# Optimization experiments

Measured on AMD Instinct MI355X. Metric: run time of the kernel, lower is better.

Reference implementation:

```python
import math
import jax
import jax.numpy as jnp
from jax import lax

D_MODEL = 1024
BATCH = 32
SEQ = 2048
DEPTH = 4

GRID_W = 64
CTX_LEN = 256

N_MIXERS = 3
N_A_LAYERS = (DEPTH + 2) // N_MIXERS
N_B_LAYERS = (DEPTH + 1) // N_MIXERS
N_C_LAYERS = DEPTH // N_MIXERS

BLOCK = 128
WINDOW = 128
BAND = BLOCK + 2 * WINDOW

A_HEAD_DIM = 64
A_HEADS = D_MODEL // A_HEAD_DIM
A_KV_HEADS = A_HEADS // 4
A_GROUP = A_HEADS // A_KV_HEADS
A_Q_DIM = A_HEADS * A_HEAD_DIM
A_KV_DIM = A_KV_HEADS * A_HEAD_DIM
A_QKV_DIM = A_Q_DIM + 2 * A_KV_DIM

CHUNK = 128
B_WIDTH = D_MODEL
B_GROUPS = 8
B_GROUP_W = B_WIDTH // B_GROUPS

C_HEAD_DIM = 128
C_HEADS = D_MODEL // C_HEAD_DIM
C_KV_HEADS = C_HEADS // 2
C_GROUP = C_HEADS // C_KV_HEADS
C_Q_DIM = C_HEADS * C_HEAD_DIM
C_KV_DIM = C_KV_HEADS * C_HEAD_DIM
C_QKV_DIM = C_Q_DIM + 2 * C_KV_DIM

FFN_HIDDEN = int(math.ceil(8 * D_MODEL / 3 / 256)) * 256

ROPE_THETA = 10000.0
RMS_EPS = 1e-6
LN_EPS = 1e-5
NEG_INF = -1e30


def rmsnorm(x, g):
    xf = x.astype(jnp.float32)
    y = xf * lax.rsqrt(jnp.mean(xf * xf, axis=-1, keepdims=True) + RMS_EPS)
    return (y * g.astype(jnp.float32)).astype(x.dtype)


def layernorm(x, g, b):
    xf = x.astype(jnp.float32)
    mu = jnp.mean(xf, axis=-1, keepdims=True)
    var = jnp.mean(jnp.square(xf - mu), axis=-1, keepdims=True)
    y = (xf - mu) * lax.rsqrt(var + LN_EPS)
    return (y * g.astype(jnp.float32) + b.astype(jnp.float32)).astype(x.dtype)


def modulate(h, shift, scale):
    return h * (1 + scale) + shift


def axial_rope_tables(n_tokens, head_dim):
    rows = n_tokens // GRID_W
    row_pos = jnp.repeat(jnp.arange(rows, dtype=jnp.float32), GRID_W)
    col_pos = jnp.tile(jnp.arange(GRID_W, dtype=jnp.float32), rows)
    n_freq = head_dim // 4
    inv_freq = ROPE_THETA ** (-jnp.arange(n_freq, dtype=jnp.float32) / n_freq)
    angles = jnp.concatenate([row_pos[:, None] * inv_freq, col_pos[:, None] * inv_freq], axis=-1)
    return jnp.cos(angles), jnp.sin(angles)


def apply_rope(x, cos, sin):
    xf = x.astype(jnp.float32)
    x1, x2 = jnp.split(xf, 2, axis=-1)
    c = cos[None, :, None, :]
    s = sin[None, :, None, :]
    return jnp.concatenate([x1 * c - x2 * s, x2 * c + x1 * s], axis=-1).astype(x.dtype)


def joint_softmax_attend(logit_parts, value_parts, sink=None):
    sizes = [p.shape[-1] for p in logit_parts]
    logits = jnp.concatenate([p.astype(jnp.float32) for p in logit_parts], axis=-1)
    if sink is not None:
        sink_col = jnp.broadcast_to(sink.astype(jnp.float32)[None, :, :, None, None], logits.shape[:-1] + (1,))
        logits = jnp.concatenate([logits, sink_col], axis=-1)
    probs = jax.nn.softmax(logits, axis=-1)
    out = None
    offset = 0
    for size, v in zip(sizes, value_parts):
        p = probs[..., offset:offset + size].astype(v.dtype)
        term = jnp.einsum('bhgqk,bkhd->bqhgd', p, v)
        out = term if out is None else out + term
        offset += size
    return out


def window_sink_mixer(h_lat, h_ctx, w_qkv, w_o, sink, cos, sin, ctx_out):
    bsz, n, _ = h_lat.shape
    n_ctx = h_ctx.shape[1]
    nb = n // BLOCK
    scale = A_HEAD_DIM ** -0.5
    q, k, v = jnp.split(h_lat @ w_qkv, [A_Q_DIM, A_Q_DIM + A_KV_DIM], axis=-1)
    q = apply_rope(q.reshape(bsz, n, A_HEADS, A_HEAD_DIM), cos, sin) * scale
    k = apply_rope(k.reshape(bsz, n, A_KV_HEADS, A_HEAD_DIM), cos, sin)
    v = v.reshape(bsz, n, A_KV_HEADS, A_HEAD_DIM)
    k_c, v_c = jnp.split(h_ctx @ w_qkv[:, A_Q_DIM:], 2, axis=-1)
    k_c = k_c.reshape(bsz, n_ctx, A_KV_HEADS, A_HEAD_DIM)
    v_c = v_c.reshape(bsz, n_ctx, A_KV_HEADS, A_HEAD_DIM)
    sink_g = sink.reshape(A_KV_HEADS, A_GROUP)

    qb = jnp.moveaxis(q.reshape(bsz, nb, BLOCK, A_KV_HEADS, A_GROUP, A_HEAD_DIM), 1, 0)
    pad = ((0, 0), (WINDOW, WINDOW), (0, 0), (0, 0))
    kp = jnp.pad(k, pad)
    vp = jnp.pad(v, pad)

    def attend_block(args):
        q_blk, blk = args
        start = blk * BLOCK
        k_band = lax.dynamic_slice_in_dim(kp, start, BAND, axis=1)
        v_band = lax.dynamic_slice_in_dim(vp, start, BAND, axis=1)
        qpos = start + jnp.arange(BLOCK)
        kpos = start - WINDOW + jnp.arange(BAND)
        mask = (jnp.abs(qpos[:, None] - kpos[None, :]) <= WINDOW) & (kpos[None, :] >= 0) & (kpos[None, :] < n)
        s_band = jnp.einsum('bqhgd,bkhd->bhgqk', q_blk, k_band).astype(jnp.float32)
        s_band = jnp.where(mask, s_band, NEG_INF)
        s_ctx = jnp.einsum('bqhgd,bkhd->bhgqk', q_blk, k_c)
        return joint_softmax_attend([s_band, s_ctx], [v_band, v_c], sink_g)

    o = lax.map(attend_block, (qb, jnp.arange(nb)))
    y_lat = jnp.moveaxis(o, 0, 1).reshape(bsz, n, A_Q_DIM) @ w_o
    y_ctx = None
    if ctx_out:
        q_c = (h_ctx @ w_qkv[:, :A_Q_DIM]).reshape(bsz, n_ctx, A_KV_HEADS, A_GROUP, A_HEAD_DIM) * scale
        s_cc = jnp.einsum('bqhgd,bkhd->bhgqk', q_c, k_c)
        y_ctx = joint_softmax_attend([s_cc], [v_c], sink_g).reshape(bsz, n_ctx, A_Q_DIM) @ w_o
    return y_lat, y_ctx


def chunk_gmlp(h, w_in, b_in, ln_g, ln_b, w_s, b_s, w_o):
    bsz, n, _ = h.shape
    z = jax.nn.gelu(h @ w_in + b_in, approximate=False)
    u, v = jnp.split(z, 2, axis=-1)
    v = layernorm(v, ln_g, ln_b).reshape(bsz, n // CHUNK, CHUNK, B_GROUPS, B_GROUP_W)
    mixed = jnp.einsum('gpq,bnqgc->bnpgc', w_s, v) + b_s.T[None, None, :, :, None]
    return (u * mixed.reshape(bsz, n, B_WIDTH)) @ w_o


def chunk_gmlp_mixer(h_lat, h_ctx, w_in, b_in, ln_g, ln_b, w_s, b_s, w_o, ctx_out):
    y_lat = chunk_gmlp(h_lat, w_in, b_in, ln_g, ln_b, w_s, b_s, w_o)
    y_ctx = chunk_gmlp(h_ctx, w_in, b_in, ln_g, ln_b, w_s, b_s, w_o) if ctx_out else None
    return y_lat, y_ctx


def global_qknorm_mixer(h_lat, h_ctx, w_qkv, w_o, q_g, k_g, cos, sin, ctx_out):
    bsz, n, _ = h_lat.shape
    n_ctx = h_ctx.shape[1]
    nb = n // BLOCK
    scale = C_HEAD_DIM ** -0.5
    q, k, v = jnp.split(h_lat @ w_qkv, [C_Q_DIM, C_Q_DIM + C_KV_DIM], axis=-1)
    q = apply_rope(rmsnorm(q.reshape(bsz, n, C_HEADS, C_HEAD_DIM), q_g), cos, sin) * scale
    k = apply_rope(rmsnorm(k.reshape(bsz, n, C_KV_HEADS, C_HEAD_DIM), k_g), cos, sin)
    v = v.reshape(bsz, n, C_KV_HEADS, C_HEAD_DIM)
    k_c, v_c = jnp.split(h_ctx @ w_qkv[:, C_Q_DIM:], 2, axis=-1)
    k_c = rmsnorm(k_c.reshape(bsz, n_ctx, C_KV_HEADS, C_HEAD_DIM), k_g)
    v_c = v_c.reshape(bsz, n_ctx, C_KV_HEADS, C_HEAD_DIM)

    qb = jnp.moveaxis(q.reshape(bsz, nb, BLOCK, C_KV_HEADS, C_GROUP, C_HEAD_DIM), 1, 0)

    def attend_block(q_blk):
        s_lat = jnp.einsum('bqhgd,bkhd->bhgqk', q_blk, k)
        s_ctx = jnp.einsum('bqhgd,bkhd->bhgqk', q_blk, k_c)
        return joint_softmax_attend([s_lat, s_ctx], [v, v_c])

    o = lax.map(attend_block, qb)
    y_lat = jnp.moveaxis(o, 0, 1).reshape(bsz, n, C_Q_DIM) @ w_o
    y_ctx = None
    if ctx_out:
        q_c = rmsnorm((h_ctx @ w_qkv[:, :C_Q_DIM]).reshape(bsz, n_ctx, C_HEADS, C_HEAD_DIM), q_g) * scale
        q_c = q_c.reshape(bsz, n_ctx, C_KV_HEADS, C_GROUP, C_HEAD_DIM)
        s_cc = jnp.einsum('bqhgd,bkhd->bhgqk', q_c, k_c)
        y_ctx = joint_softmax_attend([s_cc], [v_c]).reshape(bsz, n_ctx, C_Q_DIM) @ w_o
    return y_lat, y_ctx


def swiglu(h, w_in, w_out):
    gate, up = jnp.split(h @ w_in, 2, axis=-1)
    return (jax.nn.silu(gate) * up) @ w_out


def setup_inputs(seed: int = 0) -> dict:
    key = jax.random.key(seed)
    ks = jax.random.split(key, 24)

    def nrm(k, shape, scale):
        return jax.random.normal(k, shape, jnp.float32) * scale

    d = D_MODEL
    return {
        'x': nrm(ks[0], (BATCH, SEQ, d), 1.0),
        'c': nrm(ks[1], (BATCH, d), 1.0),
        'ctx': nrm(ks[2], (BATCH, CTX_LEN, d), 1.0),
        'c_ctx': nrm(ks[3], (d,), 1.0),
        'ada_w': nrm(ks[4], (DEPTH, d, 6 * d), 0.5 * d ** -0.5),
        'ada_b': nrm(ks[5], (DEPTH, 6 * d), 0.01),
        'norm_g': 1.0 + nrm(ks[6], (DEPTH, 4, d), 0.01),
        'ffn_w_in': nrm(ks[7], (DEPTH, d, 2 * FFN_HIDDEN), d ** -0.5),
        'ffn_w_out': nrm(ks[8], (DEPTH, FFN_HIDDEN, d), FFN_HIDDEN ** -0.5),
        'a_w_qkv': nrm(ks[9], (N_A_LAYERS, d, A_QKV_DIM), d ** -0.5),
        'a_w_o': nrm(ks[10], (N_A_LAYERS, A_Q_DIM, d), A_Q_DIM ** -0.5),
        'a_sink': nrm(ks[11], (N_A_LAYERS, A_HEADS), 0.5),
        'b_w_in': nrm(ks[12], (N_B_LAYERS, d, 2 * B_WIDTH), d ** -0.5),
        'b_b_in': nrm(ks[13], (N_B_LAYERS, 2 * B_WIDTH), 0.01),
        'b_ln_g': 1.0 + nrm(ks[14], (N_B_LAYERS, B_WIDTH), 0.01),
        'b_ln_b': nrm(ks[15], (N_B_LAYERS, B_WIDTH), 0.01),
        'b_w_s': nrm(ks[16], (N_B_LAYERS, B_GROUPS, CHUNK, CHUNK), CHUNK ** -0.5),
        'b_b_s': 1.0 + nrm(ks[17], (N_B_LAYERS, B_GROUPS, CHUNK), 0.02),
        'b_w_o': nrm(ks[18], (N_B_LAYERS, B_WIDTH, d), B_WIDTH ** -0.5),
        'c_w_qkv': nrm(ks[19], (N_C_LAYERS, d, C_QKV_DIM), d ** -0.5),
        'c_w_o': nrm(ks[20], (N_C_LAYERS, C_Q_DIM, d), C_Q_DIM ** -0.5),
        'c_q_g': 1.0 + nrm(ks[21], (N_C_LAYERS, C_HEAD_DIM), 0.01),
        'c_k_g': 1.0 + nrm(ks[22], (N_C_LAYERS, C_HEAD_DIM), 0.01),
    }


def reference(x, c, ctx, c_ctx, ada_w, ada_b, norm_g, ffn_w_in, ffn_w_out,
              a_w_qkv, a_w_o, a_sink,
              b_w_in, b_b_in, b_ln_g, b_ln_b, b_w_s, b_b_s, b_w_o,
              c_w_qkv, c_w_o, c_q_g, c_k_g):
    n = x.shape[1]
    cos_a, sin_a = axial_rope_tables(n, A_HEAD_DIM)
    cos_c, sin_c = axial_rope_tables(n, C_HEAD_DIM)
    silu_c = jax.nn.silu(c)
    silu_cc = jax.nn.silu(c_ctx)
    ctx_s = ctx
    for i in range(DEPTH):
        ctx_out = i < DEPTH - 1
        kind = i % N_MIXERS
        j = i // N_MIXERS
        mod_l = silu_c @ ada_w[i] + ada_b[i]
        mod_c = silu_cc @ ada_w[i] + ada_b[i]
        sh_ml, sc_ml, g_ml, sh_fl, sc_fl, g_fl = [m[:, None, :] for m in jnp.split(mod_l, 6, axis=-1)]
        sh_mc, sc_mc, g_mc, sh_fc, sc_fc, g_fc = jnp.split(mod_c, 6, axis=-1)

# ... rest of the reference not shown
```

## Files before the change

kernel.hip:

```cpp
#include <hip/hip_runtime.h>
#include <hip/hip_cooperative_groups.h>
#include <cstdio>
#include <cstdint>
namespace cg = cooperative_groups;
namespace pg8 {
#define PG8_LAS __attribute__((address_space(3)))
typedef unsigned short bf16_t;
typedef short bf16x8 __attribute__((ext_vector_type(8)));
typedef float f32x4 __attribute__((ext_vector_type(4)));
typedef unsigned u32x4 __attribute__((ext_vector_type(4)));
constexpr int BM = 256, BK = 64, HALF = 128, HTB = HALF * BK * 2  , STAGE_BYTES = 8 * HTB, NXCD = 8, WGM = 8;

__host__ __device__ __forceinline__ int lds_byte(int r, int c) { const int st = (r >> 4) * 2 + (c >> 5), rr = r & 15, cc = c & 31, ob = rr * 64 + cc * 2; return st * 1024 + (ob ^ (((ob >> 9) & 1) << 5)); }
__host__ __device__ __forceinline__ void stage_rc(int b, int& R, int& C) { const int st = b / 1024, sb = b % 1024, swz = sb ^ (((sb >> 9) & 1) << 5); R = (st >> 1) * 16 + swz / 64; C = (st & 1) * 32 + (swz % 64) / 2; }
__host__ __device__ __forceinline__ int perm32(int rho) { const int n = rho >> 4, i = rho & 15; return 8 * (i >> 2) + 4 * n + (i & 3); }

struct Unit { int pm, pn; };
struct Gemm { const bf16_t* A; const bf16_t* Bt; int M, N, K; };

struct StaticOrder {
    int nM, nN, nwg, G, c;
    __host__ __device__ void init(int M, int N, int G_, int c_) { nM = M / BM; nN = N / BM; nwg = nM * nN; G = G_; c = c_; }
    __host__ __device__ bool next(int i, Unit& u) const {
        const long L = (long)i * G + c; if (L >= nwg) return false;
// ... 148 lines not shown
    PG8_WAIT_V(0);
    if constexpr (!ALIGN_EPI) { if (wr == 0) PG8_BAR; }
    PG8_BAR;
    if constexpr (Epi::AFTER_DRAIN) { E.fused(acc, cur, wr, wc, fr, fq, lds, wid, lane); S.done(cur); }
#undef PG8_SA
#undef PG8_SB
#undef PG8_STAGE
#undef PG8_LDA
#undef PG8_LDB
#undef PG8_MMA
#undef PG8_WAIT_V
#undef PG8_WAIT_L
#undef PG8_BAR
#undef PG8_SCHED
}
}
namespace pg8 {
struct EpiSwiglu {
    static constexpr bool PERM = true, AFTER_DRAIN = false;
    bf16_t* O; int ldc;
    __device__ __forceinline__ void operator()(const f32x4 (&acc)[2][2][4][2], const Unit& u, int wr, int wc, int fr, int fq) const {
        const int row0 = u.pm * BM + wr * 64 + fr; const int col0 = u.pn * HALF + wc * 32 + 8 * fq;
#pragma unroll
        for (int ai = 0; ai < 2; ++ai)
#pragma unroll
            for (int m = 0; m < 4; ++m) { bf16_t* rowp = O + (size_t)(row0 + ai * HALF + m * 16) * ldc + col0;
                float o[8];
#pragma unroll
                for (int n = 0; n < 2; ++n)
#pragma unroll
                    for (int e = 0; e < 4; ++e) { const float g = acc[ai][0][m][n][e], up = acc[ai][1][m][n][e];
                        o[n * 4 + e] = g * __builtin_amdgcn_rcpf(1.0f + __expf(-g)) * up; }
                u32x4 w; w.x = cvt_pk_bf16(o[0], o[1]); w.y = cvt_pk_bf16(o[2], o[3]); w.z = cvt_pk_bf16(o[4], o[5]); w.w = cvt_pk_bf16(o[6], o[7]);
                *(u32x4*)rowp = w; }
    }
};
}

constexpr int DM = 1024, NBATCH = 32, SEQ = 2048, CTXL = 256, MLAT = NBATCH * SEQ, MCTX = NBATCH * CTXL, MTOT = MLAT + MCTX, FFH = 2816, DEPTH = 4;
constexpr int NMODROW = 33, MODW = 6 * DM;
constexpr int LDS_BYTES = 147456;
constexpr size_t MiB = 1u << 20;
constexpr size_t OFF_MODP = 0;
constexpr size_t OFF_MODS = 26 * MiB;
constexpr size_t OFF_ROPE = 30 * MiB;
constexpr size_t OFF_WS = 32 * MiB;
constexpr size_t OFF_W = 33 * MiB;
constexpr size_t W_FI = 0, W_FO = 44 * MiB, W_AQ = 66 * MiB, W_AO = 72 * MiB, W_BI = 76 * MiB, W_BO = 80 * MiB, W_CQ = 82 * MiB, W_CO = 86 * MiB;
constexpr size_t OFF_XC = 121 * MiB;
constexpr size_t OFF_H = 153 * MiB;
constexpr size_t OFF_Y = 297 * MiB;
constexpr size_t OFF_BIG = 441 * MiB;
constexpr size_t OFF_O = OFF_BIG + 288 * MiB;
constexpr size_t WS_END = OFF_BIG + 432 * MiB;

typedef unsigned short bf16;
typedef short bf16x8 __attribute__((ext_vector_type(8)));
typedef short s16x4 __attribute__((ext_vector_type(4)));
typedef float f32x16 __attribute__((ext_vector_type(16)));
typedef float f32x4 __attribute__((ext_vector_type(4)));
typedef float f32x2 __attribute__((ext_vector_type(2)));
typedef unsigned u32x4 __attribute__((ext_vector_type(4)));
typedef unsigned u32x2 __attribute__((ext_vector_type(2)));
#define LAS __attribute__((address_space(3)))

__device__ __forceinline__ unsigned cvtpk(float lo, float hi) { unsigned r; asm volatile("v_cvt_pk_bf16_f32 %0, %1, %2" : "=v"(r) : "v"(lo), "v"(hi)); return r; }
__device__ __forceinline__ float bf2f(short s) { return __uint_as_float(((unsigned)(unsigned short)s) << 16); }
__device__ __forceinline__ float bflo(unsigned w) { return __uint_as_float(w << 16); }
__device__ __forceinline__ float bfhi(unsigned w) { return __uint_as_float(w & 0xffff0000u); }
__device__ __forceinline__ float wave_sum(float v) {
#pragma unroll
    for (int o = 1; o < 64; o <<= 1) v += __shfl_xor(v, o);
    return v;
}

namespace att {
#define SBAR() __builtin_amdgcn_sched_barrier(0)
__device__ __forceinline__ int crow(int r, int hi) { return (r & 3) + 8 * (r >> 2) + 4 * hi; }
template <int DH> __device__ __forceinline__ int kswz(int row, int colB) { return row * (DH * 2) + (colB ^ ((row & 7) << 4)); }
template <int DH> __device__ __forceinline__ int v_st(int k, int c) { const int kk = (k & ~0xC) | ((k & 4) << 1) | ((k & 8) >> 1); return ((kk >> 3) * (DH / 32) + (c >> 5)) * 512 + ((kk & 7) * 32 + (c & 31)) * 2; }
__device__ __forceinline__ int v_rd_base(int lane) { return ((lane & 3) << 3) | (((lane >> 2) & 3) << 6) | (((lane >> 4) & 1) << 5) | (((lane >> 5) & 1) << 8); }
template <int DH> constexpr int v_rd_off(int d0, int ks, int half) { return d0 * 512 + ks * (DH / 32) * 1024 + half * (DH / 32) * 512; }
template <int OFF> __device__ __forceinline__ s16x4 tr_read(int vb) { s16x4 r; asm volatile("ds_read_b64_tr_b16 %0, %1 offset:%2" : "=&v"(r) : "v"(vb), "i"(OFF) : "memory"); return r; }
template <int DH, int D0> __device__ __forceinline__ void pv_one(f32x16& od, int vb, bf16x8 pa0, bf16x8 pa1, bf16x8 pa2, bf16x8 pa3) {
  const s16x4 l0 = tr_read<v_rd_off<DH>(D0, 0, 0)>(vb), h0 = tr_read<v_rd_off<DH>(D0, 0, 1)>(vb), l1 = tr_read<v_rd_off<DH>(D0, 1, 0)>(vb), h1 = tr_read<v_rd_off<DH>(D0, 1, 1)>(vb);
  const s16x4 l2 = tr_read<v_rd_off<DH>(D0, 2, 0)>(vb), h2 = tr_read<v_rd_off<DH>(D0, 2, 1)>(vb), l3 = tr_read<v_rd_off<DH>(D0, 3, 0)>(vb), h3 = tr_read<v_rd_off<DH>(D0, 3, 1)>(vb);
  asm volatile("s_waitcnt lgkmcnt(0)" ::: "memory"); SBAR();
#define PK(L, H) (bf16x8){L[0], L[1], L[2], L[3], H[0], H[1], H[2], H[3]}
  od = __builtin_amdgcn_mfma_f32_32x32x16_bf16(pa0, PK(l0, h0), od, 0, 0, 0);
  od = __builtin_amdgcn_mfma_f32_32x32x16_bf16(pa1, PK(l1, h1), od, 0, 0, 0);
  od = __builtin_amdgcn_mfma_f32_32x32x16_bf16(pa2, PK(l2, h2), od, 0, 0, 0);
  od = __builtin_amdgcn_mfma_f32_32x32x16_bf16(pa3, PK(l3, h3), od, 0, 0, 0);
#undef PK
}
template <int DH> __device__ __forceinline__ void pv_all(f32x16* o, int vb, bf16x8 pa0, bf16x8 pa1, bf16x8 pa2, bf16x8 pa3) {
  pv_one<DH, 0>(o[0], vb, pa0, pa1, pa2, pa3); pv_one<DH, 1>(o[1], vb, pa0, pa1, pa2, pa3);
  if constexpr (DH == 128) { pv_one<DH, 2>(o[2], vb, pa0, pa1, pa2, pa3); pv_one<DH, 3>(o[3], vb, pa0, pa1, pa2, pa3); }
}
template <int DH> struct SC { static constexpr float SCALE = DH == 128 ? 0.088388347648318440f : 0.125f; static constexpr float C = SCALE * 1.4426950408889634f; static constexpr float THRS = 8.f / SCALE; };
template <int DH> __device__ __forceinline__ void partialSM(f32x16& p0, f32x16& p1, float& m_reg, float& mn, float& alpha) {
  constexpr float C = SC<DH>::C;
  float pmax = p0[0];
#pragma unroll
  for (int r = 1; r < 16; ++r) pmax = fmaxf(pmax, p0[r]);
#pragma unroll
  for (int r = 0; r < 16; ++r) pmax = fmaxf(pmax, p1[r]);
  { auto rr = __builtin_amdgcn_permlane32_swap(__float_as_uint(pmax), __float_as_uint(pmax), false, false);
// ... 171 lines not shown
#pragma unroll
    for (int i = 0; i < 32; ++i) tv[i] = W[(size_t)(k0 + 2 * i + (lane >> 5)) * N + n0 + (lane & 31)];
#pragma unroll
    for (int i = 0; i < 32; ++i) scr[(2 * i + (lane >> 5)) * 33 + (lane & 31)] = tv[i];
    asm volatile("s_waitcnt lgkmcnt(0)" ::: "memory");
    const int c = lane & 7;
#pragma unroll
    for (int j = 0; j < 4; ++j) { const int n = (lane >> 3) + 8 * j; const LAS float* s = scr + (8 * c) * 33 + n;
        u32x4 o; o.x = cvtpk(s[0 * 33], s[1 * 33]); o.y = cvtpk(s[2 * 33], s[3 * 33]); o.z = cvtpk(s[4 * 33], s[5 * 33]); o.w = cvtpk(s[6 * 33], s[7 * 33]);
        *(u32x4*)(WT + (size_t)(drow0 + n) * K + k0 + 8 * c) = o; }
    asm volatile("s_waitcnt lgkmcnt(0)" ::: "memory");
}
__device__ __forceinline__ int ffn_in_row(int n0) { return n0 < FFH ? 256 * (n0 >> 7) + (n0 & 127) : 256 * ((n0 - FFH) >> 7) + 128 + ((n0 - FFH) & 127); }

struct RowJob { const float* xin; const bf16* y; float* xout; bf16* h; const float* gate; const float* sh; const float* sc; };
template <int NR, bool HASY, bool HASH>
__device__ __forceinline__ void combine_rows(const RowJob (&J)[NR], const float* npost, const float* npre, int lane, float gmul) {
    f32x4 xv[NR][4]; u32x2 yv[NR][4];
#pragma unroll
    for (int q = 0; q < NR; ++q)
#pragma unroll
        for (int j = 0; j < 4; ++j) { xv[q][j] = ((const f32x4*)J[q].xin)[lane + 64 * j]; if constexpr (HASY) yv[q][j] = ((const u32x2*)J[q].y)[lane + 64 * j]; }
    if constexpr (HASY) {
        float rstd[NR];
#pragma unroll
        for (int q = 0; q < NR; ++q) { float ss = 0.f;
#pragma unroll
            for (int j = 0; j < 4; ++j) { const float a = bflo(yv[q][j].x), b = bfhi(yv[q][j].x), c = bflo(yv[q][j].y), d = bfhi(yv[q][j].y); ss += (a * a + b * b) + (c * c + d * d); }
            rstd[q] = rsqrtf(wave_sum(ss) * (1.0f / DM) + 1e-6f) * gmul; }
#pragma unroll
        for (int j = 0; j < 4; ++j) { const f32x4 n4 = ((const f32x4*)npost)[lane + 64 * j];
#pragma unroll
            for (int q = 0; q < NR; ++q) { const f32x4 g4 = ((const f32x4*)J[q].gate)[lane + 64 * j];
                const f32x4 yf = {bflo(yv[q][j].x), bfhi(yv[q][j].x), bflo(yv[q][j].y), bfhi(yv[q][j].y)};
                xv[q][j] = xv[q][j] + g4 * (yf * rstd[q] * n4);
                ((f32x4*)J[q].xout)[lane + 64 * j] = xv[q][j]; } }
    }
    if constexpr (HASH) {
        float rstd[NR];
#pragma unroll
        for (int q = 0; q < NR; ++q) { float ss = 0.f;
#pragma unroll
            for (int j = 0; j < 4; ++j) ss += (xv[q][j].x * xv[q][j].x + xv[q][j].y * xv[q][j].y) + (xv[q][j].z * xv[q][j].z + xv[q][j].w * xv[q][j].w);
            rstd[q] = rsqrtf(wave_sum(ss) * (1.0f / DM) + 1e-6f); }
#pragma unroll
        for (int j = 0; j < 4; ++j) { const f32x4 n4 = ((const f32x4*)npre)[lane + 64 * j];
#pragma unroll
            for (int q = 0; q < NR; ++q) { const f32x4 s4 = ((const f32x4*)J[q].sc)[lane + 64 * j], b4 = ((const f32x4*)J[q].sh)[lane + 64 * j];
                const f32x4 hv = (xv[q][j] * rstd[q] * n4) * (s4 + 1.0f) + b4;
                u32x2 w; w.x = cvtpk(hv.x, hv.y); w.y = cvtpk(hv.z, hv.w); ((u32x2*)J[q].h)[lane + 64 * j] = w; } }
    }
}

struct Args { const float* in[23]; float* out; unsigned char* ws; int ph_lo, ph_hi; };

__global__ void __launch_bounds__(512, 2) mega(Args args) {
    extern __shared__ __attribute__((aligned(16))) unsigned char lds[];
    cg::grid_group grid = cg::this_grid();
    const int G = gridDim.x, bx = blockIdx.x;
    const int vcu = (G % 8 == 0) ? (bx % 8) * (G / 8) + bx / 8 : bx;
    const int NGW = G * 8;
    const int lo = args.ph_lo, hi = args.ph_hi;
    unsigned char* ws = args.ws;
    const float* x_in = args.in[0]; const float* c_in = args.in[1]; const float* ctx_in = args.in[2]; const float* cctx_in = args.in[3];
    const float* ada_w = args.in[4]; const float* ada_b = args.in[5]; const float* norm_g = args.in[6];
    float* modp = (float*)(ws + OFF_MODP); float* mods = (float*)(ws + OFF_MODS);
    float* cosA = (float*)(ws + OFF_ROPE); float* sinA = cosA + 2048 * 32; float* cosC = sinA + 2048 * 32; float* sinC = cosC + 2048 * 64;
    bf16* Wsb = (bf16*)(ws + OFF_WS);
    unsigned char* Wb = ws + OFF_W;
    float* XC = (float*)(ws + OFF_XC); float* XL = args.out;
    bf16* Hb = (bf16*)(ws + OFF_H); bf16* Yb = (bf16*)(ws + OFF_Y); bf16* QKV = (bf16*)(ws + OFF_BIG); bf16* Ob = (bf16*)(ws + OFF_O); bf16* HID = (bf16*)(ws + OFF_BIG);
    int ph = 0;
#ifndef PH_MASK
#define PH_MASK 0xffff
#endif
#define RUN(p) (lo <= (p) && (p) < hi)
#define ON(b) ((PH_MASK >> (b)) & 1)
#ifndef G1MASK
#define G1MASK 7
#endif
#ifndef ATMASK
#define ATMASK 3
#endif
#define ATK(k) ((ATMASK >> (k)) & 1)
#define G1K(k) ((G1MASK >> (k)) & 1)
#define SEAM(p) do { if (RUN(p) && RUN((p) + 1)) grid.sync(); } while (0)

#ifndef NPRO
#define NPRO 1
#endif
    for (int prep = 0; prep < NPRO; ++prep) {
    if (prep) { grid.sync(); ph -= 3; }
    int tid = threadIdx.x; asm volatile("" : "+v"(tid));
    const int lane = tid & 63, wave = __builtin_amdgcn_readfirstlane(tid >> 6), gw = vcu * 8 + wave;
    if (ON(0) && RUN(ph)) {
        LAS float* scr = (LAS float*)((LAS unsigned char*)lds + wave * 16896);
        for (int it = gw; it < 96 * 8; it += NGW) {
            const int cb = it % 96, ks = it / 96, k0 = ks * 128;
            for (int idx = lane; idx < NMODROW * 128; idx += 64) { const int r = idx >> 7, kk = idx & 127; const float v = r < 32 ? c_in[r * DM + k0 + kk] : cctx_in[k0 + kk];
                scr[idx] = v / (1.0f + __expf(-v)); }
            asm volatile("s_waitcnt lgkmcnt(0)" ::: "memory");
            f32x4 acc[NMODROW];
#pragma unroll
            for (int r = 0; r < NMODROW; ++r) acc[r] = (f32x4){0.f, 0.f, 0.f, 0.f};
            const int li = cb / 24, col0 = (cb % 24) * 256 + lane * 4;
            const float* wp = ada_w + ((size_t)li * DM + k0) * MODW + col0;
#pragma unroll 2
            for (int kk = 0; kk < 128; ++kk) { const f32x4 w4 = *(const f32x4*)(wp + (size_t)kk * MODW);
#pragma unroll
                for (int r = 0; r < NMODROW; ++r) { const float s = scr[r * 128 + kk]; acc[r] = acc[r] + w4 * s; } }
#pragma unroll
            for (int r = 0; r < NMODROW; ++r) *(f32x4*)(modp + ((size_t)ks * NMODROW + r) * (4 * MODW) + li * MODW + col0) = acc[r];
            asm volatile("s_waitcnt lgkmcnt(0)" ::: "memory");
        }
        {
            constexpr int I_FI = 16 * 176, I_FO = 44 * 32, I_AQ = 16 * 48, I_AO = 16 * 32, I_BI = 16 * 64, I_BO = 16 * 32, I_CQ = 16 * 64, I_CO = 16 * 32;
            constexpr int NIT = 4 * I_FI + 4 * I_FO + 2 * I_AQ + 2 * I_AO + I_BI + I_BO + I_CQ + I_CO;
            for (int it = NGW - 1 - gw; it < NIT; it += NGW) {
                int r = it;
                if (r < 4 * I_FI) { const int l = r / I_FI; r %= I_FI; const int kb = r / 176, nb = r % 176;
                    transpose_item(args.in[7] + (size_t)l * DM * 2 * FFH, DM, 2 * FFH, (bf16*)(Wb + W_FI) + (size_t)l * 2 * FFH * DM, kb * 64, nb * 32, ffn_in_row(nb * 32), scr, lane); continue; } r -= 4 * I_FI;
                if (r < 4 * I_FO) { const int l = r / I_FO; r %= I_FO; const int kb = r / 32, nb = r % 32;
                    transpose_item(args.in[8] + (size_t)l * FFH * DM, FFH, DM, (bf16*)(Wb + W_FO) + (size_t)l * DM * FFH, kb * 64, nb * 32, nb * 32, scr, lane); continue; } r -= 4 * I_FO;
                if (r < 2 * I_AQ) { const int l = r / I_AQ; r %= I_AQ; const int kb = r / 48, nb = r % 48;
                    transpose_item(args.in[9] + (size_t)l * DM * 1536, DM, 1536, (bf16*)(Wb + W_AQ) + (size_t)l * 1536 * DM, kb * 64, nb * 32, nb * 32, scr, lane); continue; } r -= 2 * I_AQ;
                if (r < 2 * I_AO) { const int l = r / I_AO; r %= I_AO; const int kb = r / 32, nb = r % 32;
                    transpose_item(args.in[10] + (size_t)l * DM * DM, DM, DM, (bf16*)(Wb + W_AO) + (size_t)l * DM * DM, kb * 64, nb * 32, nb * 32, scr, lane); continue; } r -= 2 * I_AO;
                if (r < I_BI) { const int kb = r / 64, nb = r % 64; transpose_item(args.in[12], DM, 2048, (bf16*)(Wb + W_BI), kb * 64, nb * 32, nb * 32, scr, lane); continue; } r -= I_BI;
                if (r < I_BO) { const int kb = r / 32, nb = r % 32; transpose_item(args.in[18], DM, DM, (bf16*)(Wb + W_BO), kb * 64, nb * 32, nb * 32, scr, lane); continue; } r -= I_BO;
                if (r < I_CQ) { const int kb = r / 64, nb = r % 64; transpose_item(args.in[19], DM, 2048, (bf16*)(Wb + W_CQ), kb * 64, nb * 32, nb * 32, scr, lane); continue; } r -= I_CQ;
                { const int kb = r / 32, nb = r % 32; transpose_item(args.in[20], DM, DM, (bf16*)(Wb + W_CO), kb * 64, nb * 32, nb * 32, scr, lane); }
            }
        }
        {
            const int gt = gw * 64 + lane, NGT = NGW * 64;
            const float* wsf = args.in[16];
            for (int e = gt; e < 8 * 128 * 128 / 2; e += NGT) ((unsigned*)Wsb)[e] = cvtpk(wsf[2 * e], wsf[2 * e + 1]);
            for (int e = gt; e < 2048 * 32; e += NGT) { const int t = e >> 5, p = e & 31, j = p & 15; const float pos = (float)(p < 16 ? (t >> 6) : (t & 63));
                const float inv = exp2f(-(float)j * (13.287712379549449f / 16.0f)); const float a = pos * inv; cosA[e] = cosf(a); sinA[e] = sinf(a); }
            for (int e = gt; e < 2048 * 64; e += NGT) { const int t = e >> 6, p = e & 63, j = p & 31; const float pos = (float)(p < 32 ? (t >> 6) : (t & 63));
                const float inv = exp2f(-(float)j * (13.287712379549449f / 32.0f)); const float a = pos * inv; cosC[e] = cosf(a); sinC[e] = sinf(a); }
        }
    }
    SEAM(ph); ++ph;
    if (ON(1) && RUN(ph)) {
        const int gt = gw * 64 + lane, NGT = NGW * 64;
        for (int e = gt; e < DEPTH * NMODROW * MODW / 4; e += NGT) {
            const int c4 = e % (MODW / 4), rr = (e / (MODW / 4)) % NMODROW, li = e / (MODW / 4 * NMODROW);
            f32x4 s = *(const f32x4*)(ada_b + li * MODW + c4 * 4);
#pragma unroll
            for (int k = 0; k < 8; ++k) s = s + *(const f32x4*)(modp + ((size_t)k * NMODROW + rr) * (4 * MODW) + li * MODW + c4 * 4);
            *(f32x4*)(mods + ((size_t)li * NMODROW + rr) * MODW + c4 * 4) = s;
        }
    }
    SEAM(ph); ++ph;
    if (ON(2) && RUN(ph)) {
        for (int m0 = gw; m0 < MTOT; m0 += 2 * NGW) {
            RowJob J[2];
#pragma unroll
            for (int q = 0; q < 2; ++q) { int m = m0 + q * NGW; if (m >= MTOT) m = m0;
                const int r = m < MLAT ? (m >> 11) : 32; const float* md = mods + (size_t)r * MODW;
                J[q].xin = m < MLAT ? x_in + (size_t)m * DM : ctx_in + (size_t)(m - MLAT) * DM; J[q].y = nullptr; J[q].xout = nullptr; J[q].h = Hb + (size_t)m * DM; J[q].gate = nullptr; J[q].sh = md; J[q].sc = md + DM; }
            combine_rows<2, false, true>(J, nullptr, norm_g, lane, 1.0f);
        }
    }
    SEAM(ph); ++ph;
    }

    for (int step = 3, rep = 0; step < 3 + 8 * DEPTH; ) {
        const int li = (step - 3) >> 3, op = (step - 3) & 7;
        int tid = threadIdx.x; asm volatile("" : "+v"(tid));
        const int lane = tid & 63, wave = __builtin_amdgcn_readfirstlane(tid >> 6), gw = vcu * 8 + wave;
        const int kind = li % 3; const int ja = li / 3; const bool ctx_out = li < DEPTH - 1; const int Mact = ctx_out ? MTOT : MLAT;
        const float* ng = norm_g + (size_t)li * 4 * DM;
        const bool noop = (op == 1 && kind == 1);
        if (RUN(ph) && !noop) {
            if (ON(3) && ((op == 0 && kind != 1) || op == 3 || op == 6)) {
                pg8::Gemm g; pg8::EpiBf16<0> E; E.bias = nullptr; E.split_cols = 0; E.split_stride = 0; E.scale0 = 1.f;
                if (op == 0) { const int N1 = kind == 0 ? 1536 : 2048; g.A = Hb; g.Bt = kind == 0 ? (const bf16*)(Wb + W_AQ) + (size_t)ja * 1536 * DM : (const bf16*)(Wb + W_CQ); g.M = MTOT; g.N = N1; g.K = DM; E.O = QKV; E.ldc = N1; }
                else if (op == 3) { g.A = Ob; g.Bt = kind == 0 ? (const bf16*)(Wb + W_AO) + (size_t)ja * DM * DM : kind == 1 ? (const bf16*)(Wb + W_BO) : (const bf16*)(Wb + W_CO); g.M = Mact; g.N = DM; g.K = DM; E.O = Yb; E.ldc = DM; }
                else { g.A = HID; g.Bt = (const bf16*)(Wb + W_FO) + (size_t)li * DM * FFH; g.M = Mact; g.N = DM; g.K = FFH; E.O = Yb; E.ldc = DM; }
                pg8::StaticOrder S; S.init(g.M, g.N, G, bx);
                pg8::gemm_phase<pg8::EpiBf16<0>, pg8::StaticOrder, true, true>((PG8_LAS unsigned char*)lds, g, S, E);
            }
            else if (ON(4) && op == 0) {
                pg8::Gemm g{Hb, (const bf16*)(Wb + W_BI), MTOT, 2048, DM}; pg8::StaticOrder S; S.init(MTOT, 2048, G, bx);
                pg8::EpiBf16<1> E{QKV, 2048, args.in[13], 0, 0, 1.f}; pg8::gemm_phase<pg8::EpiBf16<1>, pg8::StaticOrder, true, true>((PG8_LAS unsigned char*)lds, g, S, E);
            }
            else if (ON(5) && op == 5) {
                pg8::Gemm g{Hb, (const bf16*)(Wb + W_FI) + (size_t)li * 2 * FFH * DM, Mact, 2 * FFH, DM}; pg8::StaticOrder S; S.init(Mact, 2 * FFH, G, bx);
                pg8::EpiSwiglu E{HID, FFH}; pg8::gemm_phase<pg8::EpiSwiglu, pg8::StaticOrder, true, true>((PG8_LAS unsigned char*)lds, g, S, E);
            }
            else if (ON(6) && op == 1) {
                if (kind == 0) {
                    for (int m = gw; m < MLAT; m += NGW) { const int t = m & 2047; bf16* kp = QKV + (size_t)m * 1536 + 1024 + (lane >> 4) * 64 + (lane & 15) * 2;
                        const unsigned w1 = *(const unsigned*)kp, w2 = *(const unsigned*)(kp + 32);
                        const f32x2 c = *(const f32x2*)(cosA + t * 32 + (lane & 15) * 2), s = *(const f32x2*)(sinA + t * 32 + (lane & 15) * 2);
                        const float a0 = bflo(w1), a1 = bfhi(w1), b0 = bflo(w2), b1 = bfhi(w2);
                        *(unsigned*)kp = cvtpk(a0 * c.x - b0 * s.x, a1 * c.y - b1 * s.y); *(unsigned*)(kp + 32) = cvtpk(b0 * c.x + a0 * s.x, b1 * c.y + a1 * s.y); }
                } else {
                    const float* kg = args.in[22];
                    for (int m = gw; m < MTOT; m += NGW) { bf16* kp = QKV + (size_t)m * 2048 + 1024 + (lane >> 4) * 128 + (lane & 15) * 4; const int i0 = (lane & 15) * 4;
                        const u32x2 w1 = *(const u32x2*)kp, w2 = *(const u32x2*)(kp + 64);
                        float a[4] = {bflo(w1.x), bfhi(w1.x), bflo(w1.y), bfhi(w1.y)}, b[4] = {bflo(w2.x), bfhi(w2.x), bflo(w2.y), bfhi(w2.y)};
                        float ss = 0.f;
#pragma unroll
                        for (int j = 0; j < 4; ++j) ss += a[j] * a[j] + b[j] * b[j];
                        ss += __shfl_xor(ss, 1); ss += __shfl_xor(ss, 2); ss += __shfl_xor(ss, 4); ss += __shfl_xor(ss, 8);
                        const float rstd = rsqrtf(ss * (1.0f / 128.0f) + 1e-6f);
                        const f32x4 g1 = *(const f32x4*)(kg + i0), g2 = *(const f32x4*)(kg + 64 + i0);
#pragma unroll
                        for (int j = 0; j < 4; ++j) { a[j] *= rstd * g1[j]; b[j] *= rstd * g2[j]; }
                        if (m < MLAT) { const int t = m & 2047; const f32x4 c = *(const f32x4*)(cosC + t * 64 + i0), s = *(const f32x4*)(sinC + t * 64 + i0);
#pragma unroll
                            for (int j = 0; j < 4; ++j) { const float x1 = a[j], x2 = b[j]; a[j] = x1 * c[j] - x2 * s[j]; b[j] = x2 * c[j] + x1 * s[j]; } }
                        u32x2 o1, o2; o1.x = cvtpk(a[0], a[1]); o1.y = cvtpk(a[2], a[3]); o2.x = cvtpk(b[0], b[1]); o2.y = cvtpk(b[2], b[3]);
                        *(u32x2*)kp = o1; *(u32x2*)(kp + 64) = o2; }
// ... 48 lines not shown
                        float s = 0.f;
#pragma unroll
                        for (int j = 0; j < 16; ++j) s += f[j];
                        const float mean = wave_sum(s) * (1.0f / 1024.0f); float q = 0.f;
#pragma unroll
                        for (int j = 0; j < 16; ++j) { const float dd = f[j] - mean; q += dd * dd; }
                        const float rstd = rsqrtf(wave_sum(q) * (1.0f / 1024.0f) + 1e-5f);
                        if (lane == 0) stat[wave * 16 + rr] = (f32x2){mean, rstd}; }
                    __syncthreads();
                    for (int gi = 0; gi < 4; ++gi) {
                        const int g = gh * 4 + gi;
                        const f32x4 lg0 = *(const f32x4*)(lng + g * 128 + sc), lg1 = *(const f32x4*)(lng + g * 128 + sc + 4), lb0 = *(const f32x4*)(lnb + g * 128 + sc), lb1 = *(const f32x4*)(lnb + g * 128 + sc + 4);
#pragma unroll
                        for (int l = 0; l < 4; ++l) { const int rl = sr + 32 * l; const bf16x8 raw = *(const bf16x8*)(QKV + (row0 + rl) * 2048 + 1024 + g * 128 + sc);
                            const f32x2 st = stat[rl]; float f[8];
#pragma unroll
                            for (int j = 0; j < 8; ++j) f[j] = (bf2f(raw[j]) - st.x) * st.y * (j < 4 ? lg0[j & 3] : lg1[j & 3]) + (j < 4 ? lb0[j & 3] : lb1[j & 3]);
                            u32x4 w = {cvtpk(f[0], f[1]), cvtpk(f[2], f[3]), cvtpk(f[4], f[5]), cvtpk(f[6], f[7])};
                            *(u32x4*)(V_lds + (l >> 1) * TB + att::v_st<128>(sr + 32 * (l & 1), sc)) = w; }
                        bf16x8 pa[2][4];
#pragma unroll
                        for (int T = 0; T < 2; ++T)
#pragma unroll
                            for (int ks = 0; ks < 4; ++ks) pa[T][ks] = *(const bf16x8*)(Wsb + (size_t)g * 16384 + (32 * rb + r32) * 128 + 64 * T + 16 * ks + 8 * hh);
                        __syncthreads();
                        f32x16 o[2]; o[0] = f32x16{}; o[1] = f32x16{};
                        if (chh == 0) {
                            att::pv_one<128, 0>(o[0], vb0, pa[0][0], pa[0][1], pa[0][2], pa[0][3]); att::pv_one<128, 1>(o[1], vb0, pa[0][0], pa[0][1], pa[0][2], pa[0][3]);
                            att::pv_one<128, 0>(o[0], vb0 + TB, pa[1][0], pa[1][1], pa[1][2], pa[1][3]); att::pv_one<128, 1>(o[1], vb0 + TB, pa[1][0], pa[1][1], pa[1][2], pa[1][3]);
                        } else {
                            att::pv_one<128, 2>(o[0], vb0, pa[0][0], pa[0][1], pa[0][2], pa[0][3]); att::pv_one<128, 3>(o[1], vb0, pa[0][0], pa[0][1], pa[0][2], pa[0][3]);
                            att::pv_one<128, 2>(o[0], vb0 + TB, pa[1][0], pa[1][1], pa[1][2], pa[1][3]); att::pv_one<128, 3>(o[1], vb0 + TB, pa[1][0], pa[1][1], pa[1][2], pa[1][3]);
                        }
                        { bf16* stg = (bf16*)((char*)lds + 2 * TB + 1024) + wave * 2048;
#pragma unroll
                          for (int r = 0; r < 16; ++r) { const int pr = att::crow(r, hh); const float bias = bsb[g * 128 + 32 * rb + pr];
#pragma unroll
                            for (int d = 0; d < 2; ++d) { const float v = o[d][r] + bias; stg[pr * 64 + d * 32 + r32] = (bf16)(cvtpk(v, v) & 0xffffu); } }
                          asm volatile("s_waitcnt lgkmcnt(0)" ::: "memory");
#pragma unroll
                          for (int i = 0; i < 4; ++i) { const int row = i * 8 + (lane >> 3), ch = lane & 7; const bf16x8 mv = *(const bf16x8*)(stg + row * 64 + ch * 8);
                            const size_t gr = row0 + 32 * rb + row; const int col = g * 128 + 64 * chh + ch * 8;
                            const bf16x8 uv = *(const bf16x8*)(QKV + gr * 2048 + col); float f[8];
#pragma unroll
                            for (int e = 0; e < 8; ++e) f[e] = bf2f(uv[e]) * bf2f(mv[e]);
                            u32x4 w = {cvtpk(f[0], f[1]), cvtpk(f[2], f[3]), cvtpk(f[4], f[5]), cvtpk(f[6], f[7])};
                            *(u32x4*)(Ob + gr * DM + col) = w; } }
                        __syncthreads();
                    }
                }

            }
            else if (ON(9) && op == 4) {
                for (int m0 = gw; m0 < Mact; m0 += 2 * NGW) {
                    RowJob J[2];
#pragma unroll
                    for (int q = 0; q < 2; ++q) { int m = m0 + q * NGW; if (m >= Mact) m = m0;
                        const int r = m < MLAT ? (m >> 11) : 32; const float* md = mods + ((size_t)li * NMODROW + r) * MODW;
                        J[q].xin = m < MLAT ? (li == 0 ? x_in : XL) + (size_t)m * DM : (li == 0 ? ctx_in : XC) + (size_t)(m - MLAT) * DM;
                        J[q].xout = m < MLAT ? XL + (size_t)m * DM : XC + (size_t)(m - MLAT) * DM;
                        J[q].y = Yb + (size_t)m * DM; J[q].h = Hb + (size_t)m * DM; J[q].gate = md + 2 * DM; J[q].sh = md + 3 * DM; J[q].sc = md + 4 * DM; }
                    combine_rows<2, true, true>(J, ng + DM, ng + 2 * DM, lane, 1.0f);
                }
            }
            else if (ON(10) && op == 7) {
                const bool last = li == DEPTH - 1;
                for (int m0 = gw; m0 < Mact; m0 += 2 * NGW) {
                    RowJob J[2];
#pragma unroll
                    for (int q = 0; q < 2; ++q) { int m = m0 + q * NGW; if (m >= Mact) m = m0;
                        const int r = m < MLAT ? (m >> 11) : 32; const float* md = mods + ((size_t)li * NMODROW + r) * MODW; const float* mdn = md + (size_t)NMODROW * MODW;
                        float* xio = m < MLAT ? XL + (size_t)m * DM : XC + (size_t)(m - MLAT) * DM;
                        J[q].xin = xio; J[q].xout = xio; J[q].y = Yb + (size_t)m * DM; J[q].h = Hb + (size_t)m * DM; J[q].gate = md + 5 * DM; J[q].sh = mdn; J[q].sc = mdn + DM; }
                    if (last) combine_rows<2, true, false>(J, ng + 3 * DM, nullptr, lane, 1.0f);
                    else combine_rows<2, true, true>(J, ng + 3 * DM, ng + 4 * DM, lane, 1.0f);
                }
            }
        }
        if (!noop && step + 1 < 3 + 8 * DEPTH) { if (RUN(ph) && RUN(ph + 1)) grid.sync(); }
#ifdef REP_MASK
        if (((REP_MASK >> (step - 3)) & 1) && rep == 0) { rep = 1; continue; }
        rep = 0;
#endif
        ++step; ++ph;
    }
#undef RUN
#undef SEAM
}

#ifndef MK_MULTI
#define MK_MULTI 0
#endif
extern "C" void kernel_launch(void* const* d_in, const int* in_sizes, int n_in, void* d_out, int out_size, void* d_ws, size_t ws_size, hipStream_t stream) {
    static int grid = 0;
    if (grid == 0) {
        if (n_in != 23 || ws_size < WS_END) { fprintf(stderr, "kernel_launch: unexpected n_in %d / ws_size %zu (need %zu)\n", n_in, ws_size, (size_t)WS_END); grid = -1; return; }
        int dev = 0, cus = 0, per_cu = 0;
        hipGetDevice(&dev); hipDeviceGetAttribute(&cus, hipDeviceAttributeMultiprocessorCount, dev);
        if (hipFuncSetAttribute((const void*)mega, hipFuncAttributeMaxDynamicSharedMemorySize, LDS_BYTES) != hipSuccess) { fprintf(stderr, "kernel_launch: hipFuncSetAttribute failed\n"); grid = -1; return; }
        if (hipOccupancyMaxActiveBlocksPerMultiprocessor(&per_cu, (const void*)mega, 512, LDS_BYTES) != hipSuccess || per_cu < 1) { fprintf(stderr, "kernel_launch: occupancy query says %d\n", per_cu); per_cu = 1; }
        (void)hipGetLastError();
        grid = cus * per_cu;
        fprintf(stderr, "kernel_launch: grid %d (cus %d x %d)\n", grid, cus, per_cu);
    }
    if (grid < 0) return;
    Args a{};
    for (int i = 0; i < 23; ++i) a.in[i] = (const float*)d_in[i];
    a.out = (float*)d_out; a.ws = (unsigned char*)d_ws;
#if MK_MULTI
    const int nph = 3 + 8 * DEPTH;
    for (int p = 0; p < nph; ++p) { a.ph_lo = p; a.ph_hi = p + 1; hipLaunchKernelGGL(mega, dim3(grid), dim3(512), LDS_BYTES, stream, a); }
#else
    a.ph_lo = 0; a.ph_hi = 1000;
    void* params[] = {&a};
    hipError_t e = hipLaunchCooperativeKernel((const void*)mega, dim3(grid), dim3(512), params, LDS_BYTES, stream);
    if (e != hipSuccess) fprintf(stderr, "kernel_launch: cooperative launch failed: %s (grid %d)\n", hipGetErrorString(e), grid);
#endif
}
```

Measured before the change: 10.25 ms.

## Replace cooperative grid.sync with hierarchical per-XCD atomic barrier and contiguous combine spans

Adds a two-level barrier: blocks first arrive on a per-XCD counter, and one block per XCD then joins a top-level counter, replacing cooperative grid.sync after the first seam. The aim is to cut cross-die synchronisation cost over the many phase seams. Separately, the row-combine phases now give each wave a contiguous span of rows and cache the modulation vectors per batch row instead of interleaving rows across waves. The new barrier needs a control region zeroed by a memset on every launch, and its timeout-based spin exits could break correctness if a barrier stalls.

```diff
diff --git a/kernel.hip b/kernel.hip
--- a/kernel.hip
+++ b/kernel.hip
@@ -224,7 +224,10 @@
 constexpr size_t OFF_Y = 297 * MiB;
 constexpr size_t OFF_BIG = 441 * MiB;
 constexpr size_t OFF_O = OFF_BIG + 288 * MiB;
-constexpr size_t WS_END = OFF_BIG + 432 * MiB;
+constexpr size_t OFF_CTL = OFF_BIG + 432 * MiB;
+constexpr size_t CTL_BYTES = 65536;
+constexpr size_t WS_END = OFF_CTL + 1 * MiB;
+constexpr int LDS_XB = LDS_BYTES - 64;
 
 typedef unsigned short bf16;
 typedef short bf16x8 __attribute__((ext_vector_type(8)));
@@ -502,6 +505,122 @@
     }
 }
 
+template <bool HASY, bool HASH>
+__device__ __forceinline__ void combine_span(int mb, int me, const float* xin_lat, const float* xin_ctx, float* xout_lat, float* xout_ctx, const bf16* Y, bf16* H,
+                                             const float* gate0, const float* npost, const float* sh0, const float* sc0, const float* npre, int lane, float gmul) {
+    int cur_r = -1; f32x4 A1[4], A2[4], B2[4];
+    for (int m = mb; m < me;) {
+        const int r = m < MLAT ? (m >> 11) : 32;
+        if (r != cur_r) { cur_r = r;
+#pragma unroll
+            for (int j = 0; j < 4; ++j) {
+                if constexpr (HASY) A1[j] = ((const f32x4*)(gate0 + (size_t)r * MODW))[lane + 64 * j] * ((const f32x4*)npost)[lane + 64 * j] * gmul;
+                if constexpr (HASH) { A2[j] = ((const f32x4*)npre)[lane + 64 * j] * (((const f32x4*)(sc0 + (size_t)r * MODW))[lane + 64 * j] + 1.0f); B2[j] = ((const f32x4*)(sh0 + (size_t)r * MODW))[lane + 64 * j]; } } }
+        const int mn = m + 1; const bool two = mn < me && (mn < MLAT ? (mn >> 11) : 32) == r;
+        const int mq[2] = {m, two ? mn : m};
+        f32x4 xv[2][4]; u32x2 yv[2][4];
+#pragma unroll
+        for (int q = 0; q < 2; ++q) { const int mm = mq[q]; const float* xi = mm < MLAT ? xin_lat + (size_t)mm * DM : xin_ctx + (size_t)(mm - MLAT) * DM;
+#pragma unroll
+            for (int j = 0; j < 4; ++j) { xv[q][j] = ((const f32x4*)xi)[lane + 64 * j]; if constexpr (HASY) yv[q][j] = ((const u32x2*)(Y + (size_t)mm * DM))[lane + 64 * j]; } }
+        if constexpr (HASY) {
+            float rstd[2];
+#pragma unroll
+            for (int q = 0; q < 2; ++q) { float ss = 0.f;
+#pragma unroll
+                for (int j = 0; j < 4; ++j) { const float a = bflo(yv[q][j].x), b = bfhi(yv[q][j].x), c = bflo(yv[q][j].y), d = bfhi(yv[q][j].y); ss += (a * a + b * b) + (c * c + d * d); }
+                rstd[q] = rsqrtf(wave_sum(ss) * (1.0f / DM) + 1e-6f); }
+#pragma unroll
+            for (int q = 0; q < 2; ++q) { const int mm = mq[q]; float* xo = mm < MLAT ? xout_lat + (size_t)mm * DM : xout_ctx + (size_t)(mm - MLAT) * DM;
+#pragma unroll
+                for (int j = 0; j < 4; ++j) { const f32x4 yf = {bflo(yv[q][j].x), bfhi(yv[q][j].x), bflo(yv[q][j].y), bfhi(yv[q][j].y)};
+                    xv[q][j] = xv[q][j] + A1[j] * (yf * rstd[q]); ((f32x4*)xo)[lane + 64 * j] = xv[q][j]; } }
+        }
+        if constexpr (HASH) {
+            float rstd[2];
+#pragma unroll
+            for (int q = 0; q < 2; ++q) { float ss = 0.f;
+#pragma unroll
+                for (int j = 0; j < 4; ++j) ss += (xv[q][j].x * xv[q][j].x + xv[q][j].y * xv[q][j].y) + (xv[q][j].z * xv[q][j].z + xv[q][j].w * xv[q][j].w);
+                rstd[q] = rsqrtf(wave_sum(ss) * (1.0f / DM) + 1e-6f); }
+#pragma unroll
+            for (int q = 0; q < 2; ++q) { const int mm = mq[q];
+#pragma unroll
+                for (int j = 0; j < 4; ++j) { const f32x4 hv = (xv[q][j] * rstd[q]) * A2[j] + B2[j];
+                    u32x2 w; w.x = cvtpk(hv.x, hv.y); w.y = cvtpk(hv.z, hv.w); ((u32x2*)(H + (size_t)mm * DM))[lane + 64 * j] = w; } }
+        }
+        m += two ? 2 : 1;
+    }
+}
+
+#define XB_TMO      128
+#define XB_XCNT(j)  (256  + 64 * (j))
+#define XB_XSUB(j)  (1280 + 64 * (j))
+#define XB_XGEN(j)  (2304 + 64 * (j))
+#define XB_TOP      3328
+#define XB_TOPGEN   3392
+#define XCD_BAR_WORDS 3456
+#define XB_SPIN_CAP (1u << 18)
+
+__device__ __forceinline__ unsigned xb_ld(unsigned* p)              { return __hip_atomic_load(p, __ATOMIC_RELAXED, __HIP_MEMORY_SCOPE_AGENT); }
+__device__ __forceinline__ unsigned xb_add(unsigned* p, unsigned v) { return __hip_atomic_fetch_add(p, v, __ATOMIC_RELAXED, __HIP_MEMORY_SCOPE_AGENT); }
+__device__ __forceinline__ unsigned xb_xcc_id() { return (unsigned)__builtin_amdgcn_s_getreg((3 << 11) | 20) & 0xFu; }
+#define XB_SPIN(cond, bar) do { unsigned _sp = 0; while (cond) { __builtin_amdgcn_s_sleep(1); \
+    if ((++_sp & 255u) == 0u) { if (xb_ld(&(bar)[XB_TMO])) break; if (_sp > XB_SPIN_CAP) { atomicAdd(&(bar)[XB_TMO], 1u); break; } } } } while (0)
+
+struct XcdBarrier {
+    unsigned* bar; unsigned x;
+    volatile LAS unsigned* st;
+};
+
+__device__ __forceinline__ XcdBarrier xcd_barrier_post(unsigned* bar, volatile LAS unsigned* st) {
+    XcdBarrier b; b.bar = bar; b.x = xb_xcc_id(); b.st = st;
+    if (threadIdx.x == 0) (void)xb_add(&bar[XB_XCNT(b.x)], 1u);
+    return b;
+}
+__device__ __forceinline__ void xcd_barrier_complete(unsigned* bar, unsigned x, unsigned& nloc, unsigned& nx) {
+    const unsigned G = gridDim.x * gridDim.y * gridDim.z;
+    unsigned sum, cnt, mine, sp = 0u;
+    for (;;) {
+        sum = 0u; cnt = 0u; mine = 0u;
+#pragma unroll
+        for (unsigned j = 0; j < 16; ++j) { const unsigned c = xb_ld(&bar[XB_XCNT(j)]); sum += c; cnt += (c > 0u) ? 1u : 0u; mine = (j == x) ? c : mine; }
+        if (sum == G) break;
+        __builtin_amdgcn_s_sleep(1);
+        if ((++sp & 255u) == 0u) { if (xb_ld(&bar[XB_TMO])) break; if (sp > XB_SPIN_CAP) { atomicAdd(&bar[XB_TMO], 1u); break; } }
+    }
+    nloc = mine > 0u ? mine : 1u; nx = cnt > 0u ? cnt : 1u;
+}
+
+__device__ __forceinline__ void xcd_barrier(const XcdBarrier& b) {
+    asm volatile("s_waitcnt vmcnt(0)" ::: "memory");
+    __syncthreads();
+    if (threadIdx.x == 0) {
+        unsigned* bar = b.bar;
+        __builtin_amdgcn_s_waitcnt(0);
+        unsigned nloc = b.st[0], nx = b.st[1];
+        if (nloc == 0u) { xcd_barrier_complete(bar, b.x, nloc, nx); b.st[0] = nloc; b.st[1] = nx; }
+        const unsigned old = xb_add(&bar[XB_XSUB(b.x)], 1u);
+        const unsigned gen = old / nloc;
+        if (old + 1u == (gen + 1u) * nloc) {
+            __builtin_amdgcn_fence(__ATOMIC_RELEASE, "agent");
+            asm volatile("s_waitcnt vmcnt(0)" ::: "memory");
+            const unsigned og = xb_add(&bar[XB_TOP], 1u);
+            const unsigned tg = og / nx;
+            if (og + 1u == (tg + 1u) * nx) xb_add(&bar[XB_TOPGEN], 1u);
+            else XB_SPIN(xb_ld(&bar[XB_TOPGEN]) == tg, bar);
+            __builtin_amdgcn_fence(__ATOMIC_ACQUIRE, "agent");
+            xb_add(&bar[XB_XGEN(b.x)], 1u);
+            asm volatile("s_waitcnt vmcnt(0)" ::: "memory");
+        } else {
+            XB_SPIN(xb_ld(&bar[XB_XGEN(b.x)]) == gen, bar);
+            __builtin_amdgcn_fence(__ATOMIC_ACQUIRE, "agent");
+            asm volatile("s_waitcnt vmcnt(0)" ::: "memory");
+        }
+    }
+    __syncthreads();
+}
+
 struct Args { const float* in[23]; float* out; unsigned char* ws; int ph_lo, ph_hi; };
 
 __global__ void __launch_bounds__(512, 2) mega(Args args) {
@@ -520,7 +639,12 @@
     unsigned char* Wb = ws + OFF_W;
     float* XC = (float*)(ws + OFF_XC); float* XL = args.out;
     bf16* Hb = (bf16*)(ws + OFF_H); bf16* Yb = (bf16*)(ws + OFF_Y); bf16* QKV = (bf16*)(ws + OFF_BIG); bf16* Ob = (bf16*)(ws + OFF_O); bf16* HID = (bf16*)(ws + OFF_BIG);
+    if (threadIdx.x < 16) ((LAS unsigned*)((LAS unsigned char*)lds + LDS_XB))[threadIdx.x] = 0u;
+    __syncthreads();
+    const XcdBarrier xbar = xcd_barrier_post((unsigned*)(ws + OFF_CTL), (volatile LAS unsigned*)((LAS unsigned char*)lds + LDS_XB));
+    bool first_seam = true;
     int ph = 0;
+#define GSYNC() do { if (first_seam) { grid.sync(); first_seam = false; } else xcd_barrier(xbar); } while (0)
 #ifndef PH_MASK
 #define PH_MASK 0xffff
 #endif
@@ -534,13 +658,16 @@
 #endif
 #define ATK(k) ((ATMASK >> (k)) & 1)
 #define G1K(k) ((G1MASK >> (k)) & 1)
-#define SEAM(p) do { if (RUN(p) && RUN((p) + 1)) grid.sync(); } while (0)
+#define SEAM(p) do { if (RUN(p) && RUN((p) + 1)) GSYNC(); } while (0)
 
 #ifndef NPRO
 #define NPRO 1
 #endif
+#ifdef EXTRA_SYNCS
+    for (int es = 0; es < EXTRA_SYNCS; ++es) GSYNC();
+#endif
     for (int prep = 0; prep < NPRO; ++prep) {
-    if (prep) { grid.sync(); ph -= 3; }
+    if (prep) { GSYNC(); ph -= 3; }
     int tid = threadIdx.x; asm volatile("" : "+v"(tid));
     const int lane = tid & 63, wave = __builtin_amdgcn_readfirstlane(tid >> 6), gw = vcu * 8 + wave;
     if (ON(0) && RUN(ph)) {
@@ -605,14 +732,8 @@
     }
     SEAM(ph); ++ph;
     if (ON(2) && RUN(ph)) {
-        for (int m0 = gw; m0 < MTOT; m0 += 2 * NGW) {
-            RowJob J[2];
-#pragma unroll
-            for (int q = 0; q < 2; ++q) { int m = m0 + q * NGW; if (m >= MTOT) m = m0;
-                const int r = m < MLAT ? (m >> 11) : 32; const float* md = mods + (size_t)r * MODW;
-                J[q].xin = m < MLAT ? x_in + (size_t)m * DM : ctx_in + (size_t)(m - MLAT) * DM; J[q].y = nullptr; J[q].xout = nullptr; J[q].h = Hb + (size_t)m * DM; J[q].gate = nullptr; J[q].sh = md; J[q].sc = md + DM; }
-            combine_rows<2, false, true>(J, nullptr, norm_g, lane, 1.0f);
-        }
+        { const int rpw = (MTOT + NGW - 1) / NGW, mb = gw * rpw, me = mb + rpw < MTOT ? mb + rpw : MTOT;
+          combine_span<false, true>(mb, me, x_in, ctx_in, nullptr, nullptr, nullptr, Hb, nullptr, nullptr, mods, mods + DM, norm_g, lane, 1.0f); }
     }
     SEAM(ph); ++ph;
     }
@@ -767,32 +888,17 @@
 
             }
             else if (ON(9) && op == 4) {
-                for (int m0 = gw; m0 < Mact; m0 += 2 * NGW) {
-                    RowJob J[2];
-#pragma unroll
-                    for (int q = 0; q < 2; ++q) { int m = m0 + q * NGW; if (m >= Mact) m = m0;
-                        const int r = m < MLAT ? (m >> 11) : 32; const float* md = mods + ((size_t)li * NMODROW + r) * MODW;
-                        J[q].xin = m < MLAT ? (li == 0 ? x_in : XL) + (size_t)m * DM : (li == 0 ? ctx_in : XC) + (size_t)(m - MLAT) * DM;
-                        J[q].xout = m < MLAT ? XL + (size_t)m * DM : XC + (size_t)(m - MLAT) * DM;
-                        J[q].y = Yb + (size_t)m * DM; J[q].h = Hb + (size_t)m * DM; J[q].gate = md + 2 * DM; J[q].sh = md + 3 * DM; J[q].sc = md + 4 * DM; }
-                    combine_rows<2, true, true>(J, ng + DM, ng + 2 * DM, lane, 1.0f);
-                }
+                { const int rpw = (Mact + NGW - 1) / NGW, mb = gw * rpw, me = mb + rpw < Mact ? mb + rpw : Mact; const float* ml = mods + (size_t)li * NMODROW * MODW; const bool first = li == 0 && !rep;
+                  combine_span<true, true>(mb, me, first ? x_in : XL, first ? ctx_in : XC, XL, XC, Yb, Hb, ml + 2 * DM, ng + DM, ml + 3 * DM, ml + 4 * DM, ng + 2 * DM, lane, rep ? 0.0f : 1.0f); }
             }
             else if (ON(10) && op == 7) {
                 const bool last = li == DEPTH - 1;
-                for (int m0 = gw; m0 < Mact; m0 += 2 * NGW) {
-                    RowJob J[2];
-#pragma unroll
-                    for (int q = 0; q < 2; ++q) { int m = m0 + q * NGW; if (m >= Mact) m = m0;
-                        const int r = m < MLAT ? (m >> 11) : 32; const float* md = mods + ((size_t)li * NMODROW + r) * MODW; const float* mdn = md + (size_t)NMODROW * MODW;
-                        float* xio = m < MLAT ? XL + (size_t)m * DM : XC + (size_t)(m - MLAT) * DM;
-                        J[q].xin = xio; J[q].xout = xio; J[q].y = Yb + (size_t)m * DM; J[q].h = Hb + (size_t)m * DM; J[q].gate = md + 5 * DM; J[q].sh = mdn; J[q].sc = mdn + DM; }
-                    if (last) combine_rows<2, true, false>(J, ng + 3 * DM, nullptr, lane, 1.0f);
-                    else combine_rows<2, true, true>(J, ng + 3 * DM, ng + 4 * DM, lane, 1.0f);
-                }
+                { const int rpw = (Mact + NGW - 1) / NGW, mb = gw * rpw, me = mb + rpw < Mact ? mb + rpw : Mact; const float* ml = mods + (size_t)li * NMODROW * MODW; const float* mn = ml + (size_t)NMODROW * MODW;
+                  if (last) combine_span<true, false>(mb, me, XL, XC, XL, XC, Yb, Hb, ml + 5 * DM, ng + 3 * DM, nullptr, nullptr, nullptr, lane, rep ? 0.0f : 1.0f);
+                  else combine_span<true, true>(mb, me, XL, XC, XL, XC, Yb, Hb, ml + 5 * DM, ng + 3 * DM, mn, mn + DM, ng + 4 * DM, lane, rep ? 0.0f : 1.0f); }
             }
         }
-        if (!noop && step + 1 < 3 + 8 * DEPTH) { if (RUN(ph) && RUN(ph + 1)) grid.sync(); }
+        if (!noop && step + 1 < 3 + 8 * DEPTH) { if (RUN(ph) && RUN(ph + 1)) GSYNC(); }
 #ifdef REP_MASK
         if (((REP_MASK >> (step - 3)) & 1) && rep == 0) { rep = 1; continue; }
         rep = 0;
@@ -819,6 +925,7 @@
         fprintf(stderr, "kernel_launch: grid %d (cus %d x %d)\n", grid, cus, per_cu);
     }
     if (grid < 0) return;
+    if (hipMemsetAsync((char*)d_ws + OFF_CTL, 0, CTL_BYTES, stream) != hipSuccess) { fprintf(stderr, "kernel_launch: memset failed\n"); return; }
     Args a{};
     for (int i = 0; i < 23; ++i) a.in[i] = (const float*)d_in[i];
     a.out = (float*)d_out; a.ws = (unsigned char*)d_ws;
```

Measured after the change: 9.309 ms. -9.1%, faster.
